# Performance work log

Measured on AMD Instinct MI355X. Metric: run time of the kernel, lower is better.

The kernel has to match this reference:

```python
"""Hybrid bidirectional encoder trunk: DEPTH interleaved post-norm (DeepNorm) layers.
Layer i uses token mixer (i mod 2): 0 = multi-scale centred pooling mixer (PoolFormer style),
1 = 2-D neighbourhood attention over a GRID_W-wide token grid (NATTEN style). Each mixer branch
is widened Mamba-block style: its single input projection also yields a SiLU gate path of the
branch width that multiplies the branch output before the single output projection.
The same parameter arrays are applied to two request batches:
  x_prompt (BATCH, SEQ, D_MODEL)        -> y_prompt (BATCH, SEQ, D_MODEL)
  x_sample (DEC_BATCH, DEC_SEQ, D_MODEL) -> y_sample (DEC_BATCH, DEC_SEQ, D_MODEL)
"""
import jax, jax.numpy as jnp
from jax import lax
import numpy as np

D_MODEL = 1024
BATCH = 8
SEQ = 8192
DEPTH = 2
DEC_BATCH = 4
DEC_SEQ = 4096

GRID_W = 64
N_MIXERS = 2
N_POOL_LAYERS = (DEPTH + 1) // 2
N_NA_LAYERS = DEPTH // 2
POOL_EXPAND = 2
POOL_WIDTH = POOL_EXPAND * D_MODEL
POOL_WINDOWS = (2, 4, 8, 16)
N_POOL_GROUPS = len(POOL_WINDOWS)
POOL_GROUP_W = POOL_WIDTH // N_POOL_GROUPS
NA_WIDTH = D_MODEL
NA_HEAD_DIM = 32
NA_HEADS = NA_WIDTH // NA_HEAD_DIM
WIN_H = 8
WIN_W = 16
NA_SCALE = NA_HEAD_DIM ** -0.5
LN_EPS = 1e-5
DEEPNORM_ALPHA = (2 * DEPTH) ** 0.25
DEEPNORM_BETA = (8 * DEPTH) ** -0.25


def layer_norm(x, g, b):
    x32 = x.astype(jnp.float32)
    mu = jnp.mean(x32, axis=-1, keepdims=True)
    var = jnp.mean(jnp.square(x32 - mu), axis=-1, keepdims=True)
    y = (x32 - mu) * lax.rsqrt(var + LN_EPS) * g.astype(jnp.float32) + b.astype(jnp.float32)
    return y.astype(x.dtype)


def centred_mean_minus_self(u, w):
    '''u: (B, S, C). Mean over the centred window [t - w/2, t + w/2) clipped to the sequence
    (count excludes padding), computed from a cumulative sum, minus the token itself.'''
    seq = u.shape[1]
    h = w // 2
    u32 = u.astype(jnp.float32)
    cs = jnp.pad(jnp.cumsum(u32, axis=1), ((0, 0), (1, 0), (0, 0)))
    ext = jnp.pad(cs, ((0, 0), (h, h), (0, 0)), mode='edge')
    t = jnp.arange(seq)
    cnt = (jnp.minimum(t + h, seq) - jnp.maximum(t - h, 0)).astype(jnp.float32)
    mean = (ext[:, w:w + seq] - ext[:, :seq]) / cnt[None, :, None]
    return (mean - u32).astype(u.dtype)


def pool_branch(x, w_in, w_grp, scale, w_out):
    bsz, seq, _ = x.shape
    u, gate = jnp.split(x @ w_in, 2, axis=-1)
    ug = u.reshape(bsz, seq, N_POOL_GROUPS, POOL_GROUP_W)
    mixed = jnp.stack([centred_mean_minus_self(ug[:, :, i], POOL_WINDOWS[i])
                       for i in range(N_POOL_GROUPS)], axis=2)
    y = jnp.einsum('bsgc,gcd->bsgd', mixed, w_grp).reshape(bsz, seq, POOL_WIDTH) * scale
    return (y * jax.nn.silu(gate)) @ w_out


def neighbourhood_attention(q, k, v, rpb):
    '''q, k, v: (B, S, H, hd); rpb: (H, 2*WIN_H-1, 2*WIN_W-1). Each query attends to the
    kh x WIN_W grid window around it, clamped inside the grid. Returns (B, S, H*hd).'''
    bsz, seq = q.shape[0], q.shape[1]
    rows = seq // GRID_W
    kh = min(WIN_H, rows)
    row_start = np.clip(np.arange(rows) - kh // 2, 0, rows - kh)
    col_start = np.clip(np.arange(GRID_W) - WIN_W // 2, 0, GRID_W - WIN_W)
    col_idx = col_start[:, None] + np.arange(WIN_W)[None, :]
    dc = col_idx - np.arange(GRID_W)[:, None] + (WIN_W - 1)
    dr = row_start[:, None] + np.arange(kh)[None, :] - np.arange(rows)[:, None] + (WIN_H - 1)
    grid = lambda t: t.reshape(bsz, rows, GRID_W, NA_HEADS, NA_HEAD_DIM)
    qg, kg, vg = grid(q), grid(k), grid(v)
    rpb32 = rpb.astype(jnp.float32)

    def row_block(args):
        q_r, r0, dr_r = args
        k_w = lax.dynamic_slice_in_dim(kg, r0, kh, axis=1)[:, :, col_idx]
        v_w = lax.dynamic_slice_in_dim(vg, r0, kh, axis=1)[:, :, col_idx]
        s = jnp.einsum('bqhd,biqjhd->bhqij', q_r, k_w).astype(jnp.float32) * NA_SCALE
        bias = jnp.take(rpb32, dr_r, axis=1)[:, :, dc]
        s = s + jnp.transpose(bias, (0, 2, 1, 3))[None]
        p = jax.nn.softmax(s.reshape(bsz, NA_HEADS, GRID_W, kh * WIN_W), axis=-1).reshape(s.shape)
        return jnp.einsum('bhqij,biqjhd->bqhd', p.astype(v_w.dtype), v_w)

    out = lax.map(row_block, (jnp.moveaxis(qg, 1, 0),
                              jnp.asarray(row_start, dtype=jnp.int32),
                              jnp.asarray(dr, dtype=jnp.int32)))
    return jnp.moveaxis(out, 0, 1).reshape(bsz, seq, NA_WIDTH)


def na_branch(x, w_in, rpb, w_out):
    bsz, seq, _ = x.shape
    q, k, v, gate = jnp.split(x @ w_in, 4, axis=-1)
    heads = lambda t: t.reshape(bsz, seq, NA_HEADS, NA_HEAD_DIM)
    o = neighbourhood_attention(heads(q), heads(k), heads(v), rpb)
    return (o * jax.nn.silu(gate)) @ w_out


def trunk(x, w_in_pool, w_grp_pool, scale_pool, w_out_pool, w_in_na, rpb_na, w_out_na, ln_g, ln_b):
    for i in range(DEPTH):
        j = i // N_MIXERS
        if i % N_MIXERS == 0:
            h = pool_branch(x, w_in_pool[j], w_grp_pool[j], scale_pool[j], w_out_pool[j])
        else:
            h = na_branch(x, w_in_na[j], rpb_na[j], w_out_na[j])
        x = layer_norm(DEEPNORM_ALPHA * x + h, ln_g[i], ln_b[i])
    return x


def setup_inputs(seed: int = 0) -> dict:
    key = jax.random.key(seed)
    ks = jax.random.split(key, 11)
    f32 = jnp.float32
    nrm = lambda k, shape: jax.random.normal(k, shape, dtype=f32)
    return {
        'x_prompt': nrm(ks[0], (BATCH, SEQ, D_MODEL)),
        'x_sample': nrm(ks[1], (DEC_BATCH, DEC_SEQ, D_MODEL)),
        'w_in_pool': nrm(ks[2], (N_POOL_LAYERS, D_MODEL, 2 * POOL_WIDTH)) * D_MODEL ** -0.5,
        'w_grp_pool': nrm(ks[3], (N_POOL_LAYERS, N_POOL_GROUPS, POOL_GROUP_W, POOL_GROUP_W)) * POOL_GROUP_W ** -0.5,
        'scale_pool': 1.0 + 0.02 * nrm(ks[4], (N_POOL_LAYERS, POOL_WIDTH)),
        'w_out_pool': nrm(ks[5], (N_POOL_LAYERS, POOL_WIDTH, D_MODEL)) * (POOL_WIDTH ** -0.5 * DEEPNORM_BETA),
        'w_in_na': nrm(ks[6], (N_NA_LAYERS, D_MODEL, 4 * NA_WIDTH)) * D_MODEL ** -0.5,
        'rpb_na': 0.1 * nrm(ks[7], (N_NA_LAYERS, NA_HEADS, 2 * WIN_H - 1, 2 * WIN_W - 1)),
        'w_out_na': nrm(ks[8], (N_NA_LAYERS, NA_WIDTH, D_MODEL)) * (NA_WIDTH ** -0.5 * DEEPNORM_BETA),
        'ln_g': 1.0 + 0.02 * nrm(ks[9], (DEPTH, D_MODEL)),
        'ln_b': 0.02 * nrm(ks[10], (DEPTH, D_MODEL)),
    }


def reference(x_prompt, x_sample, w_in_pool, w_grp_pool, scale_pool, w_out_pool,
              w_in_na, rpb_na, w_out_na, ln_g, ln_b):
    y_prompt = trunk(x_prompt, w_in_pool, w_grp_pool, scale_pool, w_out_pool,
                     w_in_na, rpb_na, w_out_na, ln_g, ln_b)
    y_sample = trunk(x_sample, w_in_pool, w_grp_pool, scale_pool, w_out_pool,
                     w_in_na, rpb_na, w_out_na, ln_g, ln_b)
    return (y_prompt, y_sample)
```

## Files before the change

### kernel.hip

```cpp
#include <hip/hip_runtime.h>
#include <hip/hip_cooperative_groups.h>
#include <cstdio>
#include <cstdint>
namespace cg = cooperative_groups;

#ifndef MK_ONE_LAUNCH
#define MK_ONE_LAUNCH 1
#endif

#define LAS __attribute__((address_space(3)))
typedef unsigned short bf16_t;
typedef short bf16x8 __attribute__((ext_vector_type(8)));
typedef float f32x4 __attribute__((ext_vector_type(4)));
typedef float f32x2 __attribute__((ext_vector_type(2)));
typedef unsigned u32x4 __attribute__((ext_vector_type(4)));
typedef unsigned u32x2 __attribute__((ext_vector_type(2)));
typedef __bf16 bf2_t __attribute__((ext_vector_type(2)));

constexpr int D = 1024;
constexpr int TP = 8 * 8192, TS = 4 * 4096, T = TP + TS;
constexpr int PW = 2048;
constexpr int NHEAD = 32, HD = 32;
constexpr float LN_EPS = 1e-5f;
constexpr float DN_ALPHA = 1.4142135623730951f;
constexpr float LOG2E = 1.4426950408889634f;
constexpr float NA_QSCALE = 0.17677669529663687f * LOG2E;
constexpr int NTHREADS = 512, NWAVES = 8;
constexpr int LDS_BYTES = 131072;

constexpr size_t MiB = 1u << 20;
constexpr size_t WS_R0 = 0;
constexpr size_t WS_R1 = 160 * MiB;
constexpr size_t WS_R2 = 480 * MiB;
constexpr size_t WS_W1 = 800 * MiB;
constexpr size_t WS_W2 = 808 * MiB;
constexpr size_t WS_W3 = 810 * MiB;
constexpr size_t WS_W4 = 814 * MiB;
constexpr size_t WS_W5 = 822 * MiB;
constexpr size_t WS_END = 824 * MiB;

__device__ __forceinline__ unsigned pk2(float lo, float hi) { f32x2 v = {lo, hi}; bf2_t r = __builtin_convertvector(v, bf2_t); return __builtin_bit_cast(unsigned, r); }
__device__ __forceinline__ float bf_lo(unsigned w) { return __builtin_bit_cast(float, w << 16); }
__device__ __forceinline__ float bf_hi(unsigned w) { return __builtin_bit_cast(float, w & 0xffff0000u); }
__device__ __forceinline__ float silu_f(float x) { return x * __builtin_amdgcn_rcpf(1.0f + __builtin_amdgcn_exp2f(-LOG2E * x)); }
__device__ __forceinline__ float wave_sum(float v) {
#pragma unroll
    for (int o = 1; o < 64; o <<= 1) v += __shfl_xor(v, o);
    return v;
}
#define LDS_WAIT() asm volatile("s_waitcnt lgkmcnt(0)" ::: "memory")

namespace pg8 {
constexpr int BM = 256, BK = 64, HALF = 128, HTB = HALF * BK * 2, STAGE_BYTES = 8 * HTB, NXCD = 8, WGM = 8;
__host__ __device__ __forceinline__ int lds_byte(int r, int c) { const int st = (r >> 4) * 2 + (c >> 5), rr = r & 15, cc = c & 31, ob = rr * 64 + cc * 2; return st * 1024 + (ob ^ (((ob >> 9) & 1) << 5)); }
__host__ __device__ __forceinline__ void stage_rc(int b, int& R, int& C) { const int st = b / 1024, sb = b % 1024, swz = sb ^ (((sb >> 9) & 1) << 5); R = (st >> 1) * 16 + swz / 64; C = (st & 1) * 32 + (swz % 64) / 2; }
__host__ __device__ __forceinline__ int perm32(int rho) { const int n = rho >> 4, i = rho & 15; return 8 * (i >> 2) + 4 * n + (i & 3); }

struct Unit { int pm, pn; };
struct Gemm { const bf16_t* A; const bf16_t* Bt; int M, N, K, lda, ldb, grp_tiles; };

struct StaticOrder {
    int nM, nN, nwg, G, c;
    __host__ __device__ void init(int M, int N, int G_, int c_) { nM = M / BM; nN = N / BM; nwg = nM * nN; G = G_; c = c_; }
    __host__ __device__ bool next(int i, Unit& u) const {
        const long L = (long)i * G + c; if (L >= nwg) return false;
        int wgid = (int)L; { const int q = nwg / NXCD, r = nwg % NXCD, xcd = wgid % NXCD, off = wgid / NXCD; wgid = (xcd < r ? xcd * (q + 1) : r * (q + 1) + (xcd - r) * q) + off; }
        const int nig = WGM * nN, gid = wgid / nig, fm = gid * WGM, gsz = (nM - fm) < WGM ? (nM - fm) : WGM;
        u.pm = fm + ((wgid % nig) % gsz); u.pn = (wgid % nig) / gsz; return true;
    }
};

struct EpiBf16 {
    static constexpr bool PERM = true;
    bf16_t* O0; long d1, d2; int ldc; int split_tiles; int silu_t; float scale0;
    __device__ __forceinline__ void operator()(const f32x4 (&acc)[2][2][4][2], const Unit& u, int wr, int wc, int fr, int fq) const {
        const int t = u.pn / split_tiles; const int colt = (u.pn - t * split_tiles) * BM;
        bf16_t* base = O0 + (long)(t == 1) * d1 + (long)(t == 2) * d2;
        const float sc = t == 0 ? scale0 : 1.0f; const bool act = (t == silu_t);
        const int row0 = u.pm * BM + wr * 64 + fr, col0 = colt + wc * 32 + 8 * fq;
#pragma unroll
        for (int ai = 0; ai < 2; ++ai)
#pragma unroll
            for (int m = 0; m < 4; ++m) { bf16_t* rowp = base + (size_t)(row0 + ai * HALF + m * 16) * ldc + col0;
#pragma unroll
                for (int bj = 0; bj < 2; ++bj) { f32x4 v0 = acc[ai][bj][m][0] * sc, v1 = acc[ai][bj][m][1] * sc;
                    if (act) {
#pragma unroll
                        for (int j = 0; j < 4; ++j) { v0[j] = silu_f(v0[j]); v1[j] = silu_f(v1[j]); } }
                    u32x4 w; w.x = pk2(v0[0], v0[1]); w.y = pk2(v0[2], v0[3]); w.z = pk2(v1[0], v1[1]); w.w = pk2(v1[2], v1[3]);
                    *(u32x4*)(rowp + bj * HALF) = w; } }
    }
};
struct EpiGate {
    static constexpr bool PERM = true;
    bf16_t* Z; const bf16_t* SG; const float* scale; int ldc;
    __device__ __forceinline__ void operator()(const f32x4 (&acc)[2][2][4][2], const Unit& u, int wr, int wc, int fr, int fq) const {
        const int row0 = u.pm * BM + wr * 64 + fr, col0 = u.pn * BM + wc * 32 + 8 * fq;
        f32x4 sv[2][2];
#pragma unroll
        for (int bj = 0; bj < 2; ++bj)
#pragma unroll
            for (int n = 0; n < 2; ++n) sv[bj][n] = *(const f32x4*)(scale + col0 + bj * HALF + 4 * n);
#pragma unroll
        for (int ai = 0; ai < 2; ++ai)
#pragma unroll
            for (int m = 0; m < 4; ++m) { const size_t off = (size_t)(row0 + ai * HALF + m * 16) * ldc + col0;
#pragma unroll
                for (int bj = 0; bj < 2; ++bj) { const u32x4 g = *(const u32x4*)(SG + off + bj * HALF);
                    f32x4 v0 = acc[ai][bj][m][0] * sv[bj][0], v1 = acc[ai][bj][m][1] * sv[bj][1];
                    v0[0] *= bf_lo(g.x); v0[1] *= bf_hi(g.x); v0[2] *= bf_lo(g.y); v0[3] *= bf_hi(g.y);
                    v1[0] *= bf_lo(g.z); v1[1] *= bf_hi(g.z); v1[2] *= bf_lo(g.w); v1[3] *= bf_hi(g.w);
                    u32x4 w; w.x = pk2(v0[0], v0[1]); w.y = pk2(v0[2], v0[3]); w.z = pk2(v1[0], v1[1]); w.w = pk2(v1[2], v1[3]);
                    *(u32x4*)(Z + off + bj * HALF) = w; } }
    }
};
struct EpiRes {
    static constexpr bool PERM = false;
    float* Y; const float* res0; const float* res1; int rsplit; int ldc;
    __device__ __forceinline__ void operator()(const f32x4 (&acc)[2][2][4][2], const Unit& u, int wr, int wc, int fr, int fq) const {
        const int row0 = u.pm * BM + wr * 64 + fr, col0 = u.pn * BM + wc * 32 + 4 * fq;
        const float* rb = (u.pm * BM < rsplit) ? res0 : res1 - (size_t)rsplit * ldc;
#pragma unroll
        for (int ai = 0; ai < 2; ++ai)
#pragma unroll
            for (int m = 0; m < 4; ++m) { const size_t off = (size_t)(row0 + ai * HALF + m * 16) * ldc + col0;
#pragma unroll
                for (int bj = 0; bj < 2; ++bj)
#pragma unroll
                    for (int n = 0; n < 2; ++n) { const f32x4 r = *(const f32x4*)(rb + off + bj * HALF + n * 16);
                        *(f32x4*)(Y + off + bj * HALF + n * 16) = r * DN_ALPHA + acc[ai][bj][m][n]; }
                asm volatile("" ::: "memory"); }
    }
};

template <class Epi, bool ALIGN_EPI = true>
__device__ __forceinline__ void gemm_phase(LAS unsigned char* lds, const Gemm g, const StaticOrder& S, const Epi& E) {
    const int tid = threadIdx.x, wid = __builtin_amdgcn_readfirstlane(tid >> 6), lane = tid & 63, wr = wid >> 2, wc = wid & 3, fr = lane & 15, fq = lane >> 4;
    const int K = g.K, nt = K / BK;
    unsigned voffA[2], voffB[2];
#pragma unroll
    for (int i = 0; i < 2; ++i) { int R, C; stage_rc(tid * 16 + i * 8192, R, C); const int Rb = Epi::PERM ? ((R & ~31) + perm32(R & 31)) : R;
        voffA[i] = (unsigned)(R * g.lda + C) * 2u; voffB[i] = (unsigned)(Rb * g.ldb + C) * 2u; }
    const size_t kstep = (size_t)(BK * 2);
    const size_t hstepA = (size_t)HALF * g.lda * 2, hstepB = (size_t)HALF * g.ldb * 2;
    const size_t tstepA = 2 * hstepA, tstepB = 2 * hstepB;
    const unsigned ldsw = (unsigned)wid * 1024u;
    const int aoff = lds_byte(wr * 64 + fr, fq * 8), boff = lds_byte(wc * 32 + fr, fq * 8);
#define PG8_SA(b, h) (((b) * 2 + (h)) * HTB)
#define PG8_SB(b, h) ((4 + (b) * 2 + (h)) * HTB)
#define PG8_STAGE(bufoff, gbase, voff) do { _Pragma("unroll") for (int _i = 0; _i < 2; ++_i) \
        __builtin_amdgcn_global_load_lds((const unsigned*)((const char*)(gbase) + (voff)[_i]), (LAS unsigned*)(lds + (bufoff) + ldsw + _i * 8192), 16, 0, 0); } while (0)
#define PG8_LDA(dst, b, h) do { _Pragma("unroll") for (int m = 0; m < 4; ++m) _Pragma("unroll") for (int k = 0; k < 2; ++k) dst[m][k] = *(const LAS bf16x8*)(lds + PG8_SA(b, h) + aoff + m * 2048 + k * 1024); } while (0)
#define PG8_LDB(dst, b, h) do { _Pragma("unroll") for (int n = 0; n < 2; ++n) _Pragma("unroll") for (int k = 0; k < 2; ++k) dst[n][k] = *(const LAS bf16x8*)(lds + PG8_SB(b, h) + boff + n * 2048 + k * 1024); } while (0)
#define PG8_MMA(ai, bj, At, Bt) do { __builtin_amdgcn_s_setprio(1); _Pragma("unroll") for (int m = 0; m < 4; ++m) _Pragma("unroll") for (int n = 0; n < 2; ++n) _Pragma("unroll") for (int k = 0; k < 2; ++k) \
        acc[ai][bj][m][n] = __builtin_amdgcn_mfma_f32_16x16x32_bf16(Bt[n][k], At[m][k], acc[ai][bj][m][n], 0, 0, 0); __builtin_amdgcn_s_setprio(0); } while (0)
#define PG8_WAIT_V(n) asm volatile("s_waitcnt vmcnt(" #n ")" ::: "memory")
#define PG8_WAIT_L(n) asm volatile("s_waitcnt lgkmcnt(" #n ")" ::: "memory")
#define PG8_BAR __builtin_amdgcn_s_barrier()
#define PG8_SCHED __builtin_amdgcn_sched_barrier(0)
    Unit cur, nxt; int ui = 0;
    if (!S.next(0, cur)) return;
    f32x4 acc[2][2][4][2];
#pragma unroll
    for (int a = 0; a < 2; ++a)
#pragma unroll
        for (int b = 0; b < 2; ++b)
#pragma unroll
            for (int m = 0; m < 4; ++m)
#pragma unroll
                for (int n = 0; n < 2; ++n) acc[a][b][m][n] = (f32x4){0.f, 0.f, 0.f, 0.f};
    bf16x8 At[4][2], B0[2][2], B1[2][2];
    const char* cA = (const char*)g.A + (size_t)cur.pm * tstepA + (size_t)(cur.pn / g.grp_tiles) * K * 2; const char* cB = (const char*)g.Bt + (size_t)cur.pn * tstepB;
    PG8_STAGE(PG8_SB(0, 0), cB, voffB); PG8_STAGE(PG8_SB(0, 1), cB + hstepB, voffB); PG8_STAGE(PG8_SA(0, 0), cA, voffA); PG8_STAGE(PG8_SA(0, 1), cA + hstepA, voffA);
    if (wr == 1) PG8_BAR;
    PG8_WAIT_V(2); PG8_BAR;
    PG8_STAGE(PG8_SB(1, 0), cB + kstep, voffB); PG8_STAGE(PG8_SA(1, 0), cA + kstep, voffA); PG8_STAGE(PG8_SB(1, 1), cB + hstepB + kstep, voffB);
    PG8_WAIT_V(6); PG8_BAR;
    for (;;) {
        const bool has_next = S.next(ui + 1, nxt);
        const char* nA = has_next ? (const char*)g.A + (size_t)nxt.pm * tstepA + (size_t)(nxt.pn / g.grp_tiles) * K * 2 : cA; const char* nB = has_next ? (const char*)g.Bt + (size_t)nxt.pn * tstepB : cB;
        for (int t = 0; t < nt; t += 2) {
            const bool last = (t == nt - 2);
            const char* a1 = cA + (size_t)(t + 1) * kstep;
            const char* a2 = last ? nA : cA + (size_t)(t + 2) * kstep; const char* b2 = last ? nB : cB + (size_t)(t + 2) * kstep;
            const char* a3 = a2 + kstep; const char* b3 = b2 + kstep;
            PG8_LDB(B0, 0, 0); PG8_LDB(B1, 0, 1); PG8_SCHED; PG8_LDA(At, 0, 0); PG8_STAGE(PG8_SA(1, 1), a1 + hstepA, voffA);
            PG8_WAIT_V(8); PG8_WAIT_L(0); PG8_BAR; PG8_MMA(0, 0, At, B0); PG8_MMA(0, 1, At, B1); PG8_BAR; PG8_SCHED;
            PG8_LDA(At, 0, 1); PG8_STAGE(PG8_SB(0, 0), b2, voffB); PG8_STAGE(PG8_SB(0, 1), b2 + hstepB, voffB); PG8_STAGE(PG8_SA(0, 0), a2, voffA);
            PG8_WAIT_V(8); PG8_WAIT_L(0); PG8_BAR; PG8_MMA(1, 0, At, B0); PG8_MMA(1, 1, At, B1); PG8_BAR; PG8_SCHED;
            PG8_LDB(B0, 1, 0); PG8_LDB(B1, 1, 1); PG8_SCHED; PG8_LDA(At, 1, 0); PG8_STAGE(PG8_SA(0, 1), a2 + hstepA, voffA);
            PG8_WAIT_V(8); PG8_WAIT_L(0); PG8_BAR; PG8_MMA(0, 0, At, B0); PG8_MMA(0, 1, At, B1); PG8_BAR; PG8_SCHED;
            PG8_LDA(At, 1, 1); PG8_STAGE(PG8_SB(1, 0), b3, voffB); PG8_STAGE(PG8_SB(1, 1), b3 + hstepB, voffB); PG8_STAGE(PG8_SA(1, 0), a3, voffA);
            PG8_WAIT_V(8); PG8_WAIT_L(0); PG8_BAR; PG8_MMA(1, 0, At, B0); PG8_MMA(1, 1, At, B1); PG8_BAR; PG8_SCHED;
        }
        if constexpr (ALIGN_EPI) { if (wr == 0) PG8_BAR; }
        E(acc, cur, wr, wc, fr, fq);
        if (!has_next) break;
#pragma unroll
        for (int a = 0; a < 2; ++a)
#pragma unroll
            for (int b = 0; b < 2; ++b)
#pragma unroll
                for (int m = 0; m < 4; ++m)
#pragma unroll
                    for (int n = 0; n < 2; ++n) acc[a][b][m][n] = (f32x4){0.f, 0.f, 0.f, 0.f};
        cur = nxt; cA = nA; cB = nB; ++ui;
        if constexpr (ALIGN_EPI) { if (wr == 1) PG8_BAR; }
    }
    PG8_WAIT_V(0);
    if constexpr (!ALIGN_EPI) { if (wr == 0) PG8_BAR; }
    PG8_BAR;
#undef PG8_SA
#undef PG8_SB
#undef PG8_STAGE
#undef PG8_LDA
#undef PG8_LDB
#undef PG8_MMA
#undef PG8_WAIT_V
#undef PG8_WAIT_L
#undef PG8_BAR
#undef PG8_SCHED
}
}

__device__ __forceinline__ void transpose_item(const float* W, int K, int N, bf16_t* WT, int row_base, LAS float* scr, int kb, int nb, int lane) {
    const int k0 = 64 * kb, n0 = 32 * nb;
#pragma unroll 8
    for (int i = 0; i < 32; ++i) { const int kk = 2 * i + (lane >> 5); scr[kk * 33 + (lane & 31)] = W[(size_t)(k0 + kk) * N + n0 + (lane & 31)]; }
    LDS_WAIT();
    const int c = lane & 7;
#pragma unroll
    for (int j = 0; j < 4; ++j) { const int n = (lane >> 3) + 8 * j; const LAS float* s = scr + (8 * c) * 33 + n;
        u32x4 o; o.x = pk2(s[0 * 33], s[1 * 33]); o.y = pk2(s[2 * 33], s[3 * 33]); o.z = pk2(s[4 * 33], s[5 * 33]); o.w = pk2(s[6 * 33], s[7 * 33]);
        *(u32x4*)(WT + (size_t)(row_base + n) * K + k0 + 8 * c) = o; }
    LDS_WAIT();
}

struct Ptrs {
    const float *xp, *xs, *w_in_pool, *w_grp, *scale_pool, *w_out_pool, *w_in_na, *rpb, *w_out_na, *ln_g, *ln_b;
    float* out; unsigned char* ws;
};

__device__ __forceinline__ void p0_convert(const Ptrs& P, LAS unsigned char* lds, int vcu, int G, int wave, int lane) {
    LAS float* scr = (LAS float*)(lds + wave * 16384);
    const int gw = vcu * NWAVES + wave, NGW = G * NWAVES;
    bf16_t* Wt1 = (bf16_t*)(P.ws + WS_W1); bf16_t* Wt2 = (bf16_t*)(P.ws + WS_W2); bf16_t* Wt3 = (bf16_t*)(P.ws + WS_W3); bf16_t* Wt4 = (bf16_t*)(P.ws + WS_W4); bf16_t* Wt5 = (bf16_t*)(P.ws + WS_W5);
    constexpr int I1 = 16 * 128, I2 = 4 * 8 * 16, I3 = 32 * 32, I4 = 16 * 128, I5 = 16 * 32;
    constexpr int NITEMS = I1 + I2 + I3 + I4 + I5;
    for (int it = gw; it < NITEMS; it += NGW) {
        int r = it;
        if (r < I1) { transpose_item(P.w_in_pool, 1024, 4096, Wt1, 32 * (r % 128), scr, r / 128, r % 128, lane); continue; } r -= I1;
        if (r < I2) { const int g = r / 128, q = r % 128; transpose_item(P.w_grp + (size_t)g * 512 * 512, 512, 512, Wt2 + (size_t)g * 512 * 512, 32 * (q % 16), scr, q / 16, q % 16, lane); continue; } r -= I2;
        if (r < I3) { transpose_item(P.w_out_pool, 2048, 1024, Wt3, 32 * (r % 32), scr, r / 32, r % 32, lane); continue; } r -= I3;
        if (r < I4) { const int nb = r % 128, n0 = 32 * nb; const int rb = n0 < 2048 ? n0 : (n0 < 3072 ? n0 + 1024 : n0 - 1024);
            transpose_item(P.w_in_na, 1024, 4096, Wt4, rb, scr, r / 128, nb, lane); continue; } r -= I4;
        transpose_item(P.w_out_na, 1024, 1024, Wt5, 32 * (r % 32), scr, r / 32, r % 32, lane);
    }
    bf16_t* xb = (bf16_t*)(P.ws + WS_R0);
    const size_t nitem = (size_t)T * D / 8, gt = (size_t)(vcu * NTHREADS + wave * 64 + lane), NGT = (size_t)G * NTHREADS;
    for (size_t i = gt; i < nitem; i += NGT) {
        const size_t e = i * 8; const float* src = e < (size_t)TP * D ? P.xp + e : P.xs + (e - (size_t)TP * D);
        const f32x4 a = *(const f32x4*)src, b = *(const f32x4*)(src + 4);
        u32x4 o; o.x = pk2(a[0], a[1]); o.y = pk2(a[2], a[3]); o.z = pk2(b[0], b[1]); o.w = pk2(b[2], b[3]);
        *(u32x4*)(xb + e) = o;
    }
}

__device__ __forceinline__ void load8(const bf16_t* p, float (&v)[8]) { const u32x4 w = *(const u32x4*)p; v[0] = bf_lo(w.x); v[1] = bf_hi(w.x); v[2] = bf_lo(w.y); v[3] = bf_hi(w.y); v[4] = bf_lo(w.z); v[5] = bf_hi(w.z); v[6] = bf_lo(w.w); v[7] = bf_hi(w.w); }
__device__ __forceinline__ void pool_phase(const bf16_t* u, bf16_t* mx, int vcu, int G, int tid) {
    constexpr int CH = 32;
    const int sub = tid >> 8, t8 = tid & 255, g = t8 >> 6, h = 1 << g, c0 = t8 * 8;
    for (int ck = vcu * 2 + sub; ck < T / CH; ck += G * 2) {
        const int t0 = ck * CH;
        int s0, s1; if (t0 < TP) { s0 = t0 & ~8191; s1 = s0 + 8192; } else { s0 = TP + ((t0 - TP) & ~4095); s1 = s0 + 4096; }
        float sum[8], v[8];
#pragma unroll
        for (int j = 0; j < 8; ++j) sum[j] = 0.f;
        const int lo = max(t0 - h, s0), hi = min(t0 + h, s1);
        for (int k = lo; k < hi; ++k) { load8(u + (size_t)k * PW + c0, v);
#pragma unroll
            for (int j = 0; j < 8; ++j) sum[j] += v[j]; }
        for (int t = t0; t < t0 + CH; ++t) {
            const int wl = max(t - h, s0), wh = min(t + h, s1); const float inv = 1.0f / (float)(wh - wl);
            load8(u + (size_t)t * PW + c0, v);
            u32x4 o; o.x = pk2(sum[0] * inv - v[0], sum[1] * inv - v[1]); o.y = pk2(sum[2] * inv - v[2], sum[3] * inv - v[3]);
            o.z = pk2(sum[4] * inv - v[4], sum[5] * inv - v[5]); o.w = pk2(sum[6] * inv - v[6], sum[7] * inv - v[7]);
            *(u32x4*)(mx + (size_t)t * PW + c0) = o;
            if (t + h < s1) { load8(u + (size_t)(t + h) * PW + c0, v);
#pragma unroll
                for (int j = 0; j < 8; ++j) sum[j] += v[j]; }
            if (t - h >= s0) { load8(u + (size_t)(t - h) * PW + c0, v);
#pragma unroll
                for (int j = 0; j < 8; ++j) sum[j] -= v[j]; }
        }
    }
}

__device__ __forceinline__ void ln_phase(const float* y, const float* gam, const float* bet, float* o32, bf16_t* o16, int gw, int NGW, int lane) {
    f32x4 gv[4], bv[4];
#pragma unroll
    for (int j = 0; j < 4; ++j) { gv[j] = ((const f32x4*)gam)[lane + 64 * j]; bv[j] = ((const f32x4*)bet)[lane + 64 * j]; }
    for (int row = gw; row < T; row += NGW) {
        const f32x4* yr = (const f32x4*)(y + (size_t)row * D) + lane;
        f32x4 v[4]; float s = 0.f;
#pragma unroll
        for (int j = 0; j < 4; ++j) { v[j] = yr[64 * j]; s += (v[j][0] + v[j][1]) + (v[j][2] + v[j][3]); }
        const float mean = wave_sum(s) * (1.f / D); float s2 = 0.f;
#pragma unroll
        for (int j = 0; j < 4; ++j) { v[j] = v[j] - mean; s2 += (v[j][0] * v[j][0] + v[j][1] * v[j][1]) + (v[j][2] * v[j][2] + v[j][3] * v[j][3]); }
        const float rstd = 1.f / sqrtf(wave_sum(s2) * (1.f / D) + LN_EPS);
#pragma unroll
        for (int j = 0; j < 4; ++j) { const f32x4 o = v[j] * rstd * gv[j] + bv[j];
            if (o32) ((f32x4*)(o32 + (size_t)row * D))[lane + 64 * j] = o;
            if (o16) { u32x2 w; w.x = pk2(o[0], o[1]); w.y = pk2(o[2], o[3]); ((u32x2*)(o16 + (size_t)row * D))[lane + 64 * j] = w; } }
    }
}

__device__ __forceinline__ void na_phase(LAS unsigned char* lds, const bf16_t* q, const bf16_t* k, const bf16_t* vt, const bf16_t* sg, const float* rpb, bf16_t* og, int bid, int G, int wave, int lane) {
    LAS float* btab = (LAS float*)(lds + wave * 2048) + 16;
    const int fr = lane & 15, fq = lane >> 4;
    int hprev = -1;
    for (int unit = bid; unit < 1280 * 16; unit += G) {
        const int hg = unit & 3, j = (unit >> 2) & 3, R = unit >> 4, h = hg * 8 + wave;
        int r, rows; if (R < 1024) { r = R & 127; rows = 128; } else { r = (R - 1024) & 63; rows = 64; }
        const int rs = min(max(r - 4, 0), rows - 8), Rs = R - r + rs, drb = rs - r + 7;
        if (h != hprev) { LDS_WAIT(); for (int e = lane; e < 465; e += 64) btab[e] = rpb[h * 465 + e] * LOG2E; hprev = h; LDS_WAIT(); }
        const int c = 16 * j + fr, cstart = min(max(c - 8, 0), 48);
        const int cs0 = j == 0 ? 0 : (j == 1 ? 8 : (j == 2 ? 24 : 32));
        const size_t tq = (size_t)R * 64 + c;
        const bf16x8 qv = *(const bf16x8*)(q + tq * D + h * HD + fq * 8);
        const bf16_t* kb = k + ((size_t)Rs * 64 + cs0 + fr) * D + h * HD + fq * 8;
        f32x4 S[8][2];
#pragma unroll
        for (int i = 0; i < 8; ++i)
#pragma unroll
            for (int hf = 0; hf < 2; ++hf) { const bf16x8 kv = *(const bf16x8*)(kb + (size_t)(i * 64 + hf * 16) * D);
                S[i][hf] = __builtin_amdgcn_mfma_f32_16x16x32_bf16(kv, qv, (f32x4){0.f, 0.f, 0.f, 0.f}, 0, 0, 0); }
        const int kc0 = cs0 + fq * 4, dcb = kc0 - c + 15;
        float mx = -3.0e38f;
#pragma unroll
        for (int i = 0; i < 8; ++i)
#pragma unroll
            for (int hf = 0; hf < 2; ++hf)
#pragma unroll
                for (int jj = 0; jj < 4; ++jj) { const int kc = kc0 + hf * 16 + jj; const bool valid = (kc >= cstart) && (kc < cstart + 16);
                    const float b = btab[(drb + i) * 31 + dcb + hf * 16 + jj];
                    const float s = valid ? S[i][hf][jj] + b : -3.0e38f; S[i][hf][jj] = s; mx = fmaxf(mx, s); }
        mx = fmaxf(mx, __shfl_xor(mx, 16)); mx = fmaxf(mx, __shfl_xor(mx, 32));
        float sum = 0.f;
#pragma unroll
        for (int i = 0; i < 8; ++i)
#pragma unroll
            for (int hf = 0; hf < 2; ++hf)
#pragma unroll
                for (int jj = 0; jj < 4; ++jj) { const float p = __builtin_amdgcn_exp2f(S[i][hf][jj] - mx); S[i][hf][jj] = p; sum += p; }
        sum += __shfl_xor(sum, 16); sum += __shfl_xor(sum, 32);
        f32x4 O[2] = {(f32x4){0.f, 0.f, 0.f, 0.f}, (f32x4){0.f, 0.f, 0.f, 0.f}};
        const bf16_t* vb = vt + (size_t)(h * HD + fr) * T + (size_t)Rs * 64 + cs0 + fq * 4;
#pragma unroll
        for (int i = 0; i < 8; ++i) {
            u32x4 pw; pw.x = pk2(S[i][0][0], S[i][0][1]); pw.y = pk2(S[i][0][2], S[i][0][3]); pw.z = pk2(S[i][1][0], S[i][1][1]); pw.w = pk2(S[i][1][2], S[i][1][3]);
            const bf16x8 pv = __builtin_bit_cast(bf16x8, pw);
#pragma unroll
            for (int dt = 0; dt < 2; ++dt) { const bf16_t* vp = vb + (size_t)(dt * 16) * T + i * 64;
                const u32x2 lo = *(const u32x2*)vp, hi = *(const u32x2*)(vp + 16);
                u32x4 vw; vw.x = lo.x; vw.y = lo.y; vw.z = hi.x; vw.w = hi.y;
                O[dt] = __builtin_amdgcn_mfma_f32_16x16x32_bf16(__builtin_bit_cast(bf16x8, vw), pv, O[dt], 0, 0, 0); }
        }
        const float inv = 1.0f / sum;
#pragma unroll
        for (int dt = 0; dt < 2; ++dt) { const size_t off = tq * D + h * HD + dt * 16 + fq * 4;
            const u32x2 gw = *(const u32x2*)(sg + off);
            u32x2 w; w.x = pk2(O[dt][0] * inv * bf_lo(gw.x), O[dt][1] * inv * bf_hi(gw.x)); w.y = pk2(O[dt][2] * inv * bf_lo(gw.y), O[dt][3] * inv * bf_hi(gw.y));
            *(u32x2*)(og + off) = w; }
    }
}

struct Args { const float* in[11]; float* out; unsigned char* ws; int ph_lo, ph_hi; };

__global__ void __launch_bounds__(NTHREADS, 2) mk_fwd(Args args) {
    extern __shared__ __attribute__((aligned(16))) unsigned char lds_raw[];
    LAS unsigned char* lds = (LAS unsigned char*)lds_raw;
    const int tid = threadIdx.x, lane = tid & 63, wave = __builtin_amdgcn_readfirstlane(tid >> 6);
    const int G = gridDim.x, bx = blockIdx.x;
    const int vcu = (G % 8 == 0) ? (bx % 8) * (G / 8) + bx / 8 : bx;
    Ptrs P; P.xp = args.in[0]; P.xs = args.in[1]; P.w_in_pool = args.in[2]; P.w_grp = args.in[3]; P.scale_pool = args.in[4]; P.w_out_pool = args.in[5];
    P.w_in_na = args.in[6]; P.rpb = args.in[7]; P.w_out_na = args.in[8]; P.ln_g = args.in[9]; P.ln_b = args.in[10]; P.out = args.out; P.ws = args.ws;
    unsigned char* ws = args.ws;
    bf16_t* R0 = (bf16_t*)(ws + WS_R0); bf16_t* R1 = (bf16_t*)(ws + WS_R1); bf16_t* R2 = (bf16_t*)(ws + WS_R2);
    bf16_t* OUTB = (bf16_t*)args.out;
    bf16_t* Wt1 = (bf16_t*)(ws + WS_W1); bf16_t* Wt2 = (bf16_t*)(ws + WS_W2); bf16_t* Wt3 = (bf16_t*)(ws + WS_W3); bf16_t* Wt4 = (bf16_t*)(ws + WS_W4); bf16_t* Wt5 = (bf16_t*)(ws + WS_W5);
    const int lo = args.ph_lo, hi = args.ph_hi;
#define IN(k) (lo <= (k) && (k) < hi)
#define SEAM(k) do { if (IN(k) && IN((k) + 1)) { cg::this_grid().sync(); } } while (0)
    constexpr int NOGRP = 1 << 30;

    if (IN(0)) { p0_convert(P, lds, vcu, G, wave, lane); __syncthreads(); }
    SEAM(0);
    if (IN(1)) {
        pg8::Gemm g{R0, Wt1, T, 4096, 1024, 1024, 1024, NOGRP}; pg8::StaticOrder S; S.init(T, 4096, G, bx);
        pg8::EpiBf16 E{R1, (long)(R2 - R1), 0, PW, 8, 1, 1.0f};
        pg8::gemm_phase<pg8::EpiBf16>(lds, g, S, E);
    }
    SEAM(1);
    if (IN(2)) pool_phase(R1, OUTB, vcu, G, tid);
    SEAM(2);
    if (IN(3)) {
        pg8::Gemm g{OUTB, Wt2, T, 2048, 512, PW, 512, 2}; pg8::StaticOrder S; S.init(T, 2048, G, bx);
        pg8::EpiGate E{R1, R2, P.scale_pool, PW};
        pg8::gemm_phase<pg8::EpiGate>(lds, g, S, E);
    }
    SEAM(3);
    if (IN(4)) {
        pg8::Gemm g{R1, Wt3, T, 1024, 2048, PW, 2048, NOGRP}; pg8::StaticOrder S; S.init(T, 1024, G, bx);
        pg8::EpiRes E{P.out, P.xp, P.xs, TP, D};
        pg8::gemm_phase<pg8::EpiRes>(lds, g, S, E);
    }
    SEAM(4);
    if (IN(5)) ln_phase(P.out, P.ln_g, P.ln_b, (float*)R2, R0, vcu * NWAVES + wave, G * NWAVES, lane);
    SEAM(5);
    if (IN(6)) {
        { pg8::Gemm g{R0, Wt4, T, 3072, 1024, 1024, 1024, NOGRP}; pg8::StaticOrder S; S.init(T, 3072, G, bx);
          pg8::EpiBf16 E{R1, (long)T * D, (long)(OUTB - R1), D, 4, 2, NA_QSCALE};
          pg8::gemm_phase<pg8::EpiBf16>(lds, g, S, E); }
        { pg8::Gemm g{Wt4 + (size_t)3072 * 1024, R0, 1024, T, 1024, 1024, 1024, NOGRP}; pg8::StaticOrder S; S.init(1024, T, G, bx);
          pg8::EpiBf16 E{OUTB + (size_t)T * D, 0, 0, T, NOGRP, -1, 1.0f};
          pg8::gemm_phase<pg8::EpiBf16>(lds, g, S, E); }
    }
    SEAM(6);
    if (IN(7)) na_phase(lds, R1, R1 + (size_t)T * D, OUTB + (size_t)T * D, OUTB, P.rpb, R0, bx, G, wave, lane);
    SEAM(7);
    if (IN(8)) {
        pg8::Gemm g{R0, Wt5, T, 1024, 1024, 1024, 1024, NOGRP}; pg8::StaticOrder S; S.init(T, 1024, G, bx);
        pg8::EpiRes E{P.out, (const float*)R2, (const float*)R2, 0, D};
        pg8::gemm_phase<pg8::EpiRes>(lds, g, S, E);
    }
    SEAM(8);
    if (IN(9)) ln_phase(P.out, P.ln_g + D, P.ln_b + D, P.out, nullptr, vcu * NWAVES + wave, G * NWAVES, lane);
#undef IN
#undef SEAM
}

extern "C" void kernel_launch(void* const* d_in, const int* in_sizes, int n_in, void* d_out, int out_size, void* d_ws, size_t ws_size, hipStream_t stream) {
    static int grid = 0;
    if (grid == 0) {
        if (n_in != 11 || out_size != T * D || ws_size < WS_END) { fprintf(stderr, "kernel_launch: unexpected shapes (n_in %d, out %d, ws %zu)\n", n_in, out_size, ws_size); grid = -1; return; }
        int dev = 0, cus = 0, per_cu = 0;
        hipGetDevice(&dev); hipDeviceGetAttribute(&cus, hipDeviceAttributeMultiprocessorCount, dev);
        if (hipFuncSetAttribute((const void*)mk_fwd, hipFuncAttributeMaxDynamicSharedMemorySize, LDS_BYTES) != hipSuccess) { fprintf(stderr, "kernel_launch: hipFuncSetAttribute failed\n"); grid = -1; return; }
        hipOccupancyMaxActiveBlocksPerMultiprocessor(&per_cu, (const void*)mk_fwd, NTHREADS, LDS_BYTES);
        (void)hipGetLastError();
        if (per_cu < 1) per_cu = 1;
        grid = cus * 1;
        fprintf(stderr, "kernel_launch: cus %d per_cu %d grid %d\n", cus, per_cu, grid);
    }
    if (grid < 0) return;
    Args a{};
    for (int i = 0; i < 11; ++i) a.in[i] = (const float*)d_in[i];
    a.out = (float*)d_out; a.ws = (unsigned char*)d_ws;
#if MK_ONE_LAUNCH
    a.ph_lo = 0; a.ph_hi = 10;
    void* kargs[] = {&a};
    hipError_t e = hipLaunchCooperativeKernel((const void*)mk_fwd, dim3(grid), dim3(NTHREADS), kargs, LDS_BYTES, stream);
    if (e != hipSuccess) fprintf(stderr, "kernel_launch: cooperative launch failed: %s\n", hipGetErrorString(e));
#else
    for (int ph = 0; ph < 10; ++ph) { a.ph_lo = ph; a.ph_hi = ph + 1; hipLaunchKernelGGL(mk_fwd, dim3(grid), dim3(NTHREADS), LDS_BYTES, stream, a); }
#endif
}
```

Baseline: 4.202 ms.

## Stage neighbourhood-attention K/V rows in LDS ring buffer per row strip

The neighbourhood attention phase now gives each block a strip of 16 grid rows for a head pair. It stages the 8 K and V^T grid rows of the window into an LDS ring buffer with a swizzled layout, prefetching the next row while computing the current one. Before, every wave reloaded the overlapping K/V window from global memory for each query row. This cuts redundant global and L2 traffic but raises LDS use, which may lower occupancy, and adds two block barriers per row. A debug MK_REP macro for repeating phases is also added; it is off by default.

```diff
diff --git a/kernel.hip b/kernel.hip
--- a/kernel.hip
+++ b/kernel.hip
@@ -4,6 +4,9 @@
 #include <cstdint>
 namespace cg = cooperative_groups;
 
+#ifndef MK_REP
+#define MK_REP 0
+#endif
 #ifndef MK_ONE_LAUNCH
 #define MK_ONE_LAUNCH 1
 #endif
@@ -26,7 +29,7 @@
 constexpr float LOG2E = 1.4426950408889634f;
 constexpr float NA_QSCALE = 0.17677669529663687f * LOG2E;
 constexpr int NTHREADS = 512, NWAVES = 8;
-constexpr int LDS_BYTES = 131072;
+constexpr int LDS_BYTES = 147456;
 
 constexpr size_t MiB = 1u << 20;
 constexpr size_t WS_R0 = 0;
@@ -316,63 +319,86 @@
     }
 }
 
-__device__ __forceinline__ void na_phase(LAS unsigned char* lds, const bf16_t* q, const bf16_t* k, const bf16_t* vt, const bf16_t* sg, const float* rpb, bf16_t* og, int bid, int G, int wave, int lane) {
-    LAS float* btab = (LAS float*)(lds + wave * 2048) + 16;
-    const int fr = lane & 15, fq = lane >> 4;
-    int hprev = -1;
-    for (int unit = bid; unit < 1280 * 16; unit += G) {
-        const int hg = unit & 3, j = (unit >> 2) & 3, R = unit >> 4, h = hg * 8 + wave;
-        int r, rows; if (R < 1024) { r = R & 127; rows = 128; } else { r = (R - 1024) & 63; rows = 64; }
-        const int rs = min(max(r - 4, 0), rows - 8), Rs = R - r + rs, drb = rs - r + 7;
-        if (h != hprev) { LDS_WAIT(); for (int e = lane; e < 465; e += 64) btab[e] = rpb[h * 465 + e] * LOG2E; hprev = h; LDS_WAIT(); }
-        const int c = 16 * j + fr, cstart = min(max(c - 8, 0), 48);
-        const int cs0 = j == 0 ? 0 : (j == 1 ? 8 : (j == 2 ? 24 : 32));
-        const size_t tq = (size_t)R * 64 + c;
-        const bf16x8 qv = *(const bf16x8*)(q + tq * D + h * HD + fq * 8);
-        const bf16_t* kb = k + ((size_t)Rs * 64 + cs0 + fr) * D + h * HD + fq * 8;
-        f32x4 S[8][2];
-#pragma unroll
-        for (int i = 0; i < 8; ++i)
-#pragma unroll
-            for (int hf = 0; hf < 2; ++hf) { const bf16x8 kv = *(const bf16x8*)(kb + (size_t)(i * 64 + hf * 16) * D);
-                S[i][hf] = __builtin_amdgcn_mfma_f32_16x16x32_bf16(kv, qv, (f32x4){0.f, 0.f, 0.f, 0.f}, 0, 0, 0); }
-        const int kc0 = cs0 + fq * 4, dcb = kc0 - c + 15;
-        float mx = -3.0e38f;
-#pragma unroll
-        for (int i = 0; i < 8; ++i)
-#pragma unroll
-            for (int hf = 0; hf < 2; ++hf)
-#pragma unroll
-                for (int jj = 0; jj < 4; ++jj) { const int kc = kc0 + hf * 16 + jj; const bool valid = (kc >= cstart) && (kc < cstart + 16);
-                    const float b = btab[(drb + i) * 31 + dcb + hf * 16 + jj];
-                    const float s = valid ? S[i][hf][jj] + b : -3.0e38f; S[i][hf][jj] = s; mx = fmaxf(mx, s); }
-        mx = fmaxf(mx, __shfl_xor(mx, 16)); mx = fmaxf(mx, __shfl_xor(mx, 32));
-        float sum = 0.f;
-#pragma unroll
-        for (int i = 0; i < 8; ++i)
-#pragma unroll
-            for (int hf = 0; hf < 2; ++hf)
-#pragma unroll
-                for (int jj = 0; jj < 4; ++jj) { const float p = __builtin_amdgcn_exp2f(S[i][hf][jj] - mx); S[i][hf][jj] = p; sum += p; }
-        sum += __shfl_xor(sum, 16); sum += __shfl_xor(sum, 32);
-        f32x4 O[2] = {(f32x4){0.f, 0.f, 0.f, 0.f}, (f32x4){0.f, 0.f, 0.f, 0.f}};
-        const bf16_t* vb = vt + (size_t)(h * HD + fr) * T + (size_t)Rs * 64 + cs0 + fq * 4;
-#pragma unroll
-        for (int i = 0; i < 8; ++i) {
-            u32x4 pw; pw.x = pk2(S[i][0][0], S[i][0][1]); pw.y = pk2(S[i][0][2], S[i][0][3]); pw.z = pk2(S[i][1][0], S[i][1][1]); pw.w = pk2(S[i][1][2], S[i][1][3]);
-            const bf16x8 pv = __builtin_bit_cast(bf16x8, pw);
-#pragma unroll
-            for (int dt = 0; dt < 2; ++dt) { const bf16_t* vp = vb + (size_t)(dt * 16) * T + i * 64;
-                const u32x2 lo = *(const u32x2*)vp, hi = *(const u32x2*)(vp + 16);
-                u32x4 vw; vw.x = lo.x; vw.y = lo.y; vw.z = hi.x; vw.w = hi.y;
-                O[dt] = __builtin_amdgcn_mfma_f32_16x16x32_bf16(__builtin_bit_cast(bf16x8, vw), pv, O[dt], 0, 0, 0); }
+constexpr int NA_VOFF = 65536, NA_VPITCH = 1040, NA_BOFF = NA_VOFF + 64 * NA_VPITCH;
+__device__ __forceinline__ void na_phase(LAS unsigned char* lds, const bf16_t* q, const bf16_t* k, const bf16_t* vt, const bf16_t* sg, const float* rpb, bf16_t* og, int bid, int G, int wave, int lane, int tid) {
+    const int fr = lane & 15, fq = lane >> 4, hd2 = wave >> 2, j = wave & 3;
+    LAS float* btab = (LAS float*)(lds + NA_BOFF + hd2 * 2048) + 16;
+    const int c = 16 * j + fr, cstart = min(max(c - 8, 0), 48);
+    const int cs0 = j == 0 ? 0 : (j == 1 ? 8 : (j == 2 ? 24 : 32));
+    const int kc0 = cs0 + fq * 4, dcb = kc0 - c + 15;
+    int koff[2];
+#pragma unroll
+    for (int hf = 0; hf < 2; ++hf) { const int tok = cs0 + hf * 16 + fr; koff[hf] = tok * 128 + (((hd2 * 4 + fq) ^ ((tok >> 1) & 7)) << 4); }
+    const int voff = NA_VOFF + (hd2 * 32 + fr) * NA_VPITCH + (cs0 + fq * 4) * 2;
+    const int st_r = tid >> 3, st_c = tid & 7;
+    const int kst = st_r * 128 + ((st_c ^ ((st_r >> 1) & 7)) << 4), vst = NA_VOFF + st_r * NA_VPITCH + st_c * 16;
+    for (int strip = bid; strip < 1280; strip += G) {
+        const int hp = strip & 15, R0 = (strip >> 4) * 16, h = hp * 2 + hd2;
+        int rows, rbase; if (R0 < 1024) { rows = 128; rbase = R0 & ~127; } else { rows = 64; rbase = 1024 + ((R0 - 1024) & ~63); }
+        const bf16_t* kg = k + (size_t)st_r * D + hp * 64 + st_c * 8;
+        const bf16_t* vg = vt + (size_t)(hp * 64 + st_r) * T + st_c * 8;
+        __syncthreads();
+        for (int e = tid; e < 2 * 465; e += NTHREADS) { const int hh = e >= 465 ? 1 : 0, ee = e - hh * 465; ((LAS float*)(lds + NA_BOFF + hh * 2048))[16 + ee] = rpb[(2 * hp + hh) * 465 + ee] * LOG2E; }
+        int loaded_hi;
+        { const int r = R0 - rbase, rs = min(max(r - 4, 0), rows - 8), Rs = rbase + rs;
+#pragma unroll
+          for (int i = 0; i < 8; ++i) { const int kr = Rs + i, slot = kr & 7;
+              const u32x4 a = *(const u32x4*)(kg + (size_t)kr * 64 * D), b = *(const u32x4*)(vg + (size_t)kr * 64);
+              *(LAS u32x4*)(lds + slot * 8192 + kst) = a; *(LAS u32x4*)(lds + vst + slot * 128) = b; }
+          loaded_hi = Rs + 8; }
+        __syncthreads();
+        for (int R = R0; R < R0 + 16; ++R) {
+            const int r = R - rbase, rs = min(max(r - 4, 0), rows - 8), Rs = rbase + rs, drb = rs - r + 7;
+            bool pf = false; u32x4 pka = {0u, 0u, 0u, 0u}, pva = {0u, 0u, 0u, 0u};
+            if (R + 1 < R0 + 16) { const int rs1 = min(max(r + 1 - 4, 0), rows - 8);
+                if (rbase + rs1 + 8 > loaded_hi) { pf = true; pka = *(const u32x4*)(kg + (size_t)loaded_hi * 64 * D); pva = *(const u32x4*)(vg + (size_t)loaded_hi * 64); } }
+            const size_t tq = (size_t)R * 64 + c;
+            const bf16x8 qv = *(const bf16x8*)(q + tq * D + h * HD + fq * 8);
+            f32x4 S[8][2];
+#pragma unroll
+            for (int i = 0; i < 8; ++i) { const int slot = (Rs + i) & 7;
+#pragma unroll
+                for (int hf = 0; hf < 2; ++hf) { const bf16x8 kv = *(const LAS bf16x8*)(lds + slot * 8192 + koff[hf]);
+                    S[i][hf] = __builtin_amdgcn_mfma_f32_16x16x32_bf16(kv, qv, (f32x4){0.f, 0.f, 0.f, 0.f}, 0, 0, 0); } }
+            float mx = -3.0e38f;
+#pragma unroll
+            for (int i = 0; i < 8; ++i)
+#pragma unroll
+                for (int hf = 0; hf < 2; ++hf)
+#pragma unroll
+                    for (int jj = 0; jj < 4; ++jj) { const int kc = kc0 + hf * 16 + jj; const bool valid = (kc >= cstart) && (kc < cstart + 16);
+                        const float b = btab[(drb + i) * 31 + dcb + hf * 16 + jj];
+                        const float s = valid ? S[i][hf][jj] + b : -3.0e38f; S[i][hf][jj] = s; mx = fmaxf(mx, s); }
+            mx = fmaxf(mx, __shfl_xor(mx, 16)); mx = fmaxf(mx, __shfl_xor(mx, 32));
+            float sum = 0.f;
+#pragma unroll
+            for (int i = 0; i < 8; ++i)
+#pragma unroll
+                for (int hf = 0; hf < 2; ++hf)
+#pragma unroll
+                    for (int jj = 0; jj < 4; ++jj) { const float p = __builtin_amdgcn_exp2f(S[i][hf][jj] - mx); S[i][hf][jj] = p; sum += p; }
+            sum += __shfl_xor(sum, 16); sum += __shfl_xor(sum, 32);
+            f32x4 O[2] = {(f32x4){0.f, 0.f, 0.f, 0.f}, (f32x4){0.f, 0.f, 0.f, 0.f}};
+#pragma unroll
+            for (int i = 0; i < 8; ++i) { const int slot = (Rs + i) & 7;
+                u32x4 pw; pw.x = pk2(S[i][0][0], S[i][0][1]); pw.y = pk2(S[i][0][2], S[i][0][3]); pw.z = pk2(S[i][1][0], S[i][1][1]); pw.w = pk2(S[i][1][2], S[i][1][3]);
+                const bf16x8 pv = __builtin_bit_cast(bf16x8, pw);
+#pragma unroll
+                for (int dt = 0; dt < 2; ++dt) { const LAS unsigned char* vp = lds + voff + dt * 16 * NA_VPITCH + slot * 128;
+                    const u32x2 lo = *(const LAS u32x2*)vp, hi = *(const LAS u32x2*)(vp + 32);
+                    u32x4 vw; vw.x = lo.x; vw.y = lo.y; vw.z = hi.x; vw.w = hi.y;
+                    O[dt] = __builtin_amdgcn_mfma_f32_16x16x32_bf16(__builtin_bit_cast(bf16x8, vw), pv, O[dt], 0, 0, 0); }
+            }
+            const float inv = 1.0f / sum;
+#pragma unroll
+            for (int dt = 0; dt < 2; ++dt) { const size_t off = tq * D + h * HD + dt * 16 + fq * 4;
+                const u32x2 gw = *(const u32x2*)(sg + off);
+                u32x2 w; w.x = pk2(O[dt][0] * inv * bf_lo(gw.x), O[dt][1] * inv * bf_hi(gw.x)); w.y = pk2(O[dt][2] * inv * bf_lo(gw.y), O[dt][3] * inv * bf_hi(gw.y));
+                *(u32x2*)(og + off) = w; }
+            __syncthreads();
+            if (pf) { const int slot = loaded_hi & 7; *(LAS u32x4*)(lds + slot * 8192 + kst) = pka; *(LAS u32x4*)(lds + vst + slot * 128) = pva; ++loaded_hi; }
+            __syncthreads();
         }
-        const float inv = 1.0f / sum;
-#pragma unroll
-        for (int dt = 0; dt < 2; ++dt) { const size_t off = tq * D + h * HD + dt * 16 + fq * 4;
-            const u32x2 gw = *(const u32x2*)(sg + off);
-            u32x2 w; w.x = pk2(O[dt][0] * inv * bf_lo(gw.x), O[dt][1] * inv * bf_hi(gw.x)); w.y = pk2(O[dt][2] * inv * bf_lo(gw.y), O[dt][3] * inv * bf_hi(gw.y));
-            *(u32x2*)(og + off) = w; }
     }
 }
 
@@ -392,34 +418,35 @@
     bf16_t* Wt1 = (bf16_t*)(ws + WS_W1); bf16_t* Wt2 = (bf16_t*)(ws + WS_W2); bf16_t* Wt3 = (bf16_t*)(ws + WS_W3); bf16_t* Wt4 = (bf16_t*)(ws + WS_W4); bf16_t* Wt5 = (bf16_t*)(ws + WS_W5);
     const int lo = args.ph_lo, hi = args.ph_hi;
 #define IN(k) (lo <= (k) && (k) < hi)
+#define REPS(k) for (int rep_ = 0; rep_ < ((((MK_REP) >> (k)) & 1) ? 2 : 1); ++rep_)
 #define SEAM(k) do { if (IN(k) && IN((k) + 1)) { cg::this_grid().sync(); } } while (0)
     constexpr int NOGRP = 1 << 30;
 
-    if (IN(0)) { p0_convert(P, lds, vcu, G, wave, lane); __syncthreads(); }
+    if (IN(0)) REPS(0) { p0_convert(P, lds, vcu, G, wave, lane); __syncthreads(); }
     SEAM(0);
-    if (IN(1)) {
+    if (IN(1)) REPS(1) {
         pg8::Gemm g{R0, Wt1, T, 4096, 1024, 1024, 1024, NOGRP}; pg8::StaticOrder S; S.init(T, 4096, G, bx);
         pg8::EpiBf16 E{R1, (long)(R2 - R1), 0, PW, 8, 1, 1.0f};
         pg8::gemm_phase<pg8::EpiBf16>(lds, g, S, E);
     }
     SEAM(1);
-    if (IN(2)) pool_phase(R1, OUTB, vcu, G, tid);
+    if (IN(2)) REPS(2) pool_phase(R1, OUTB, vcu, G, tid);
     SEAM(2);
-    if (IN(3)) {
+    if (IN(3)) REPS(3) {
         pg8::Gemm g{OUTB, Wt2, T, 2048, 512, PW, 512, 2}; pg8::StaticOrder S; S.init(T, 2048, G, bx);
         pg8::EpiGate E{R1, R2, P.scale_pool, PW};
         pg8::gemm_phase<pg8::EpiGate>(lds, g, S, E);
     }
     SEAM(3);
-    if (IN(4)) {
+    if (IN(4)) REPS(4) {
         pg8::Gemm g{R1, Wt3, T, 1024, 2048, PW, 2048, NOGRP}; pg8::StaticOrder S; S.init(T, 1024, G, bx);
         pg8::EpiRes E{P.out, P.xp, P.xs, TP, D};
         pg8::gemm_phase<pg8::EpiRes>(lds, g, S, E);
     }
     SEAM(4);
-    if (IN(5)) ln_phase(P.out, P.ln_g, P.ln_b, (float*)R2, R0, vcu * NWAVES + wave, G * NWAVES, lane);
+    if (IN(5)) REPS(5) ln_phase(P.out, P.ln_g, P.ln_b, (float*)R2, R0, vcu * NWAVES + wave, G * NWAVES, lane);
     SEAM(5);
-    if (IN(6)) {
+    if (IN(6)) REPS(6) {
         { pg8::Gemm g{R0, Wt4, T, 3072, 1024, 1024, 1024, NOGRP}; pg8::StaticOrder S; S.init(T, 3072, G, bx);
           pg8::EpiBf16 E{R1, (long)T * D, (long)(OUTB - R1), D, 4, 2, NA_QSCALE};
           pg8::gemm_phase<pg8::EpiBf16>(lds, g, S, E); }
@@ -428,9 +455,9 @@
           pg8::gemm_phase<pg8::EpiBf16>(lds, g, S, E); }
     }
     SEAM(6);
-    if (IN(7)) na_phase(lds, R1, R1 + (size_t)T * D, OUTB + (size_t)T * D, OUTB, P.rpb, R0, bx, G, wave, lane);
+    if (IN(7)) REPS(7) na_phase(lds, R1, R1 + (size_t)T * D, OUTB + (size_t)T * D, OUTB, P.rpb, R0, bx, G, wave, lane, tid);
     SEAM(7);
-    if (IN(8)) {
+    if (IN(8)) REPS(8) {
         pg8::Gemm g{R0, Wt5, T, 1024, 1024, 1024, 1024, NOGRP}; pg8::StaticOrder S; S.init(T, 1024, G, bx);
         pg8::EpiRes E{P.out, (const float*)R2, (const float*)R2, 0, D};
         pg8::gemm_phase<pg8::EpiRes>(lds, g, S, E);
```

Result: faster. 3.452 ms (-17.9%).
